# Performance work log

Measured on AMD Instinct MI355X. Metric: run time of the kernel, lower is better.

## Reference

```python
"""Hybrid autoregressive decoder trunk: 4 interleaved layers alternating two token mixers.

Layer i (pre-RMSNorm, plain residual add) uses mixer (i mod 2):
  mixer A (even layers): DeepSeek-V3 style multi-head latent attention with low-rank
    compressed q / kv latents and a decoupled rotary key shared across heads; causal.
  mixer B (odd layers): gMLP spatial gating unit applied in chunks of 128 positions with a
    lower-triangular (causal, diagonal included) 128x128 mixing matrix per channel group.
Each branch is widened Mamba-block style: its single combined input projection also emits a
SiLU gate path of the branch width (2*D_MODEL) that multiplies the mixer output before the
single output projection. No separate channel mixer. One final RMSNorm.

Inputs:  x (BATCH, SEQ, D_MODEL) float32, positions (BATCH, SEQ) int32, per-layer weights.
Output:  (BATCH, SEQ, D_MODEL).
"""
import jax, jax.numpy as jnp
from jax import lax

D_MODEL = 1024
BATCH = 8
SEQ = 4096
DEPTH = 4

N_MIXERS = 2
N_MLA = (DEPTH + 1) // 2
N_SGU = DEPTH // 2
BRANCH_W = 2 * D_MODEL
MLA_HEADS = 16
NOPE_DIM = 128
ROPE_DIM = 64
V_DIM = BRANCH_W // MLA_HEADS
Q_LORA = 384
KV_LORA = 256
ROPE_THETA = 10000.0
Q_BLOCK = 128
ATTN_SCALE = (NOPE_DIM + ROPE_DIM) ** -0.5
MLA_IN_W = Q_LORA + KV_LORA + ROPE_DIM + BRANCH_W
CHUNK = 128
SGU_GROUPS = 16
SGU_GW = BRANCH_W // SGU_GROUPS
SGU_IN_W = 3 * BRANCH_W
EPS = 1e-6
LN_EPS = 1e-5


def rms_norm(x, g):
    xf = x.astype(jnp.float32)
    y = xf * lax.rsqrt(jnp.mean(xf * xf, axis=-1, keepdims=True) + EPS)
    return (y * g.astype(jnp.float32)).astype(x.dtype)


def layer_norm(x, g, b):
    xf = x.astype(jnp.float32)
    mu = jnp.mean(xf, axis=-1, keepdims=True)
    var = jnp.mean(jnp.square(xf - mu), axis=-1, keepdims=True)
    y = (xf - mu) * lax.rsqrt(var + LN_EPS)
    return (y * g.astype(jnp.float32) + b.astype(jnp.float32)).astype(x.dtype)


def rope_tables(positions, dtype):
    inv_freq = 1.0 / (ROPE_THETA ** (jnp.arange(0, ROPE_DIM, 2, dtype=jnp.float32) / ROPE_DIM))
    ang = positions.astype(jnp.float32)[..., None] * inv_freq
    return jnp.cos(ang).astype(dtype), jnp.sin(ang).astype(dtype)


def apply_rope(x, cos, sin):
    x1, x2 = jnp.split(x, 2, axis=-1)
    return jnp.concatenate([x1 * cos - x2 * sin, x2 * cos + x1 * sin], axis=-1)


def mla_branch(xn, w_in, q_norm_g, kv_norm_g, w_uq, w_ukv, cos, sin):
    """Multi-head latent attention, causal, gated. xn: (B,S,D) -> (B,S,BRANCH_W)."""
    B, S, _ = xn.shape
    h = xn @ w_in
    c_q, c_kv, k_r, gate = jnp.split(h, [Q_LORA, Q_LORA + KV_LORA, Q_LORA + KV_LORA + ROPE_DIM], axis=-1)
    c_q = rms_norm(c_q, q_norm_g)
    c_kv = rms_norm(c_kv, kv_norm_g)
    q = (c_q @ w_uq).reshape(B, S, MLA_HEADS, NOPE_DIM + ROPE_DIM)
    q_nope = q[..., :NOPE_DIM]
    q_rope = apply_rope(q[..., NOPE_DIM:], cos[:, :, None, :], sin[:, :, None, :])
    kv = (c_kv @ w_ukv).reshape(B, S, MLA_HEADS, NOPE_DIM + V_DIM)
    k_nope = kv[..., :NOPE_DIM]
    v = kv[..., NOPE_DIM:]
    k_rope = apply_rope(k_r, cos, sin)

    nb = S // Q_BLOCK
    qn_b = q_nope.reshape(B, nb, Q_BLOCK, MLA_HEADS, NOPE_DIM).transpose(1, 0, 2, 3, 4)
    qr_b = q_rope.reshape(B, nb, Q_BLOCK, MLA_HEADS, ROPE_DIM).transpose(1, 0, 2, 3, 4)
    k_pos = jnp.arange(S)
    neg = jnp.finfo(jnp.float32).min

    def attend(args):
        qn, qr, bi = args
        s = (jnp.einsum('bqhd,bkhd->bhqk', qn, k_nope, preferred_element_type=jnp.float32)
             + jnp.einsum('bqhr,bkr->bhqk', qr, k_rope, preferred_element_type=jnp.float32)) * ATTN_SCALE
        q_pos = bi * Q_BLOCK + jnp.arange(Q_BLOCK)
        causal = k_pos[None, :] <= q_pos[:, None]
        p = jax.nn.softmax(jnp.where(causal, s, neg), axis=-1).astype(v.dtype)
        return jnp.einsum('bhqk,bkhd->bqhd', p, v)

    o = lax.map(attend, (qn_b, qr_b, jnp.arange(nb)))
    o = o.transpose(1, 0, 2, 3, 4).reshape(B, S, MLA_HEADS * V_DIM)
    return o * jax.nn.silu(gate)


def sgu_branch(xn, w_in, ln_g, ln_b, w_s, b_s):
    """Chunked causal gMLP spatial gating, gated. xn: (B,S,D) -> (B,S,BRANCH_W)."""
    B, S, _ = xn.shape
    u, v, gate = jnp.split(xn @ w_in, 3, axis=-1)
    u = jax.nn.gelu(u, approximate=False)
    v = layer_norm(jax.nn.gelu(v, approximate=False), ln_g, ln_b)
    vb = v.reshape(B, S // CHUNK, CHUNK, SGU_GROUPS, SGU_GW)
    tri = jnp.tril(jnp.ones((CHUNK, CHUNK), dtype=bool))
    w = jnp.where(tri[None], w_s, 0).astype(v.dtype)
    sv = jnp.einsum('gts,bcsgd->bctgd', w, vb) + b_s.T[None, None, :, :, None].astype(v.dtype)
    return u * sv.reshape(B, S, BRANCH_W) * jax.nn.silu(gate)


def setup_inputs(seed: int = 0) -> dict:
    key = jax.random.key(seed)
    ks = jax.random.split(key, 20)
    f32 = jnp.float32
    nrm = lambda k, shape, fan_in: jax.random.normal(k, shape, f32) * (fan_in ** -0.5)
    gain = lambda k, shape: 1.0 + 0.01 * jax.random.normal(k, shape, f32)
    x = jax.random.normal(ks[0], (BATCH, SEQ, D_MODEL), f32)
    positions = jnp.broadcast_to(jnp.arange(SEQ, dtype=jnp.int32)[None, :], (BATCH, SEQ))
    return {
        "x": x,
        "positions": positions,
        "norm_g": gain(ks[1], (DEPTH, D_MODEL)),
        "final_g": gain(ks[2], (D_MODEL,)),
        "mla_w_in": nrm(ks[3], (N_MLA, D_MODEL, MLA_IN_W), D_MODEL),
        "mla_q_norm_g": gain(ks[4], (N_MLA, Q_LORA)),
        "mla_kv_norm_g": gain(ks[5], (N_MLA, KV_LORA)),
        "mla_w_uq": nrm(ks[6], (N_MLA, Q_LORA, MLA_HEADS * (NOPE_DIM + ROPE_DIM)), Q_LORA),
        "mla_w_ukv": nrm(ks[7], (N_MLA, KV_LORA, MLA_HEADS * (NOPE_DIM + V_DIM)), KV_LORA),
        "mla_w_o": nrm(ks[8], (N_MLA, BRANCH_W, D_MODEL), BRANCH_W),
        "sgu_w_in": nrm(ks[9], (N_SGU, D_MODEL, SGU_IN_W), D_MODEL),
        "sgu_ln_g": gain(ks[10], (N_SGU, BRANCH_W)),
        "sgu_ln_b": 0.01 * jax.random.normal(ks[11], (N_SGU, BRANCH_W), f32),
        "sgu_w_s": nrm(ks[12], (N_SGU, SGU_GROUPS, CHUNK, CHUNK), CHUNK),
        "sgu_b_s": gain(ks[13], (N_SGU, SGU_GROUPS, CHUNK)),
        "sgu_w_o": nrm(ks[14], (N_SGU, BRANCH_W, D_MODEL), BRANCH_W),
    }


def reference(x, positions, norm_g, final_g, mla_w_in, mla_q_norm_g, mla_kv_norm_g,
              mla_w_uq, mla_w_ukv, mla_w_o, sgu_w_in, sgu_ln_g, sgu_ln_b, sgu_w_s,
              sgu_b_s, sgu_w_o):
    cos, sin = rope_tables(positions, x.dtype)
    for i in range(DEPTH):
        xn = rms_norm(x, norm_g[i])
        j = i // N_MIXERS
        if i % N_MIXERS == 0:
            y = mla_branch(xn, mla_w_in[j], mla_q_norm_g[j], mla_kv_norm_g[j],
                           mla_w_uq[j], mla_w_ukv[j], cos, sin) @ mla_w_o[j]
        else:
            y = sgu_branch(xn, sgu_w_in[j], sgu_ln_g[j], sgu_ln_b[j],
                           sgu_w_s[j], sgu_b_s[j]) @ sgu_w_o[j]
        x = x + y
    return rms_norm(x, final_g)
```

## Files before the change

kernel.hip:

```cpp
#include <hip/hip_runtime.h>
#include <hip/hip_cooperative_groups.h>
#include <cstdio>
#include <cstdint>
#include <cmath>
namespace cg = cooperative_groups;
#ifndef MK_PINGPONG
#define MK_PINGPONG 1
#endif
#ifndef MK_PROBE
#define MK_PROBE 0
#endif

#ifndef MK_ONE_LAUNCH
#define MK_ONE_LAUNCH 1
#endif
#ifndef MK_FAST_GEMM
#define MK_FAST_GEMM 1
#endif
#ifndef MK_FAST_ATTN
#define MK_FAST_ATTN 1
#endif


__device__ __forceinline__ int opaque_tid() { int t = threadIdx.x; asm volatile("" : "+v"(t)); return t; }
namespace pg8 {
#define PG8_LAS __attribute__((address_space(3)))
typedef unsigned short bf16_t;
typedef short bf16x8 __attribute__((ext_vector_type(8)));
typedef float f32x4 __attribute__((ext_vector_type(4)));
typedef unsigned u32x4 __attribute__((ext_vector_type(4)));
constexpr int BM = 256, BK = 64, HALF = 128, HTB = HALF * BK * 2  , STAGE_BYTES = 8 * HTB, NXCD = 8, WGM = 8;

__host__ __device__ __forceinline__ int lds_byte(int r, int c) { const int st = (r >> 4) * 2 + (c >> 5), rr = r & 15, cc = c & 31, ob = rr * 64 + cc * 2; return st * 1024 + (ob ^ (((ob >> 9) & 1) << 5)); }
__host__ __device__ __forceinline__ void stage_rc(int b, int& R, int& C) { const int st = b / 1024, sb = b % 1024, swz = sb ^ (((sb >> 9) & 1) << 5); R = (st >> 1) * 16 + swz / 64; C = (st & 1) * 32 + (swz % 64) / 2; }
__host__ __device__ __forceinline__ int perm32(int rho) { const int n = rho >> 4, i = rho & 15; return 8 * (i >> 2) + 4 * n + (i & 3); }

struct Unit { int pm, pn; };
struct Gemm { const bf16_t* A; const bf16_t* Bt; int M, N, K; };

struct StaticOrder {
    int nM, nN, nwg, G, c;
    __host__ __device__ void init(int M, int N, int G_, int c_) { nM = M / BM; nN = N / BM; nwg = nM * nN; G = G_; c = c_; }
    __host__ __device__ bool next(int i, Unit& u) const {
        const long L = (long)i * G + c; if (L >= nwg) return false;
        int wgid = (int)L; { const int q = nwg / NXCD, r = nwg % NXCD, xcd = wgid % NXCD, off = wgid / NXCD; wgid = (xcd < r ? xcd * (q + 1) : r * (q + 1) + (xcd - r) * q) + off; }
        const int nig = WGM * nN, gid = wgid / nig, fm = gid * WGM, gsz = (nM - fm) < WGM ? (nM - fm) : WGM;
        u.pm = fm + ((wgid % nig) % gsz); u.pn = (wgid % nig) / gsz; return true;
    }
    __device__ __forceinline__ void a_ready(const Unit&) const {}
    __device__ __forceinline__ void done(const Unit&) const {}
};

__device__ __forceinline__ unsigned cvt_pk_bf16(float lo, float hi) { unsigned r; asm volatile("v_cvt_pk_bf16_f32 %0, %1, %2" : "=v"(r) : "v"(lo), "v"(hi)); return r; }
typedef float f32x2 __attribute__((ext_vector_type(2)));
__device__ __forceinline__ f32x2 gelu_pk(f32x2 v) {
    const f32x2 av = __builtin_elementwise_abs(v), d = av * 0.2316418882f + 1.0f;
    f32x2 t; t.x = __builtin_amdgcn_rcpf(d.x); t.y = __builtin_amdgcn_rcpf(d.y);
    f32x2 q = t * 0.5307027145f + (-0.7265760135f); q = q * t + 0.7107068705f; q = q * t + (-0.142248368f); q = q * t + 0.127414796f; q = q * t;
    const f32x2 s = (v * v) * (-0.72134752044f);
    f32x2 e; e.x = __builtin_amdgcn_exp2f(s.x); e.y = __builtin_amdgcn_exp2f(s.y);
// ... 349 lines not shown
                    else bw[m * 2 + bj] = *(const u32x4*)(XB + off + bj * 128); } }
            __builtin_amdgcn_sched_barrier(0);
#pragma unroll
            for (int m = 0; m < 4; ++m) { const int row = row0 + ai * 128 + m * 16; const size_t off = (size_t)row * DM + col0; float q = 0.f;
#pragma unroll
                for (int bj = 0; bj < 2; ++bj) { f32x4 b0, b1;
                    if constexpr (BASE_F32) { b0 = bf[(m * 2 + bj) * 2]; b1 = bf[(m * 2 + bj) * 2 + 1]; }
                    else { const u32x4 w = bw[m * 2 + bj]; b0 = (f32x4){__uint_as_float(w.x << 16), __uint_as_float(w.x & 0xffff0000u), __uint_as_float(w.y << 16), __uint_as_float(w.y & 0xffff0000u)};
                           b1 = (f32x4){__uint_as_float(w.z << 16), __uint_as_float(w.z & 0xffff0000u), __uint_as_float(w.w << 16), __uint_as_float(w.w & 0xffff0000u)}; }
                    const f32x4 o0 = b0 + acc[ai][bj][m][0], o1 = b1 + acc[ai][bj][m][1];
                    q += ((o0[0] * o0[0] + o0[1] * o0[1]) + (o0[2] * o0[2] + o0[3] * o0[3])) + ((o1[0] * o1[0] + o1[1] * o1[1]) + (o1[2] * o1[2] + o1[3] * o1[3]));
                    st16(XBo + off + bj * 128, pack8(o0, o1)); }
                q += __shfl_xor(q, 16); q += __shfl_xor(q, 32);
                if (fq == 0) SSQ[(size_t)row * 16 + u.pn * 4 + wc] = q; } }
    }
};
struct EpiSguIn { static constexpr bool PERM = true, AFTER_DRAIN = false; bf16_t* GV; bf16_t* UG; float* STAT; const float* SSQ;
    __device__ __forceinline__ void warm(const Unit& u, int wr, int wc, int fr, int fq, LAS unsigned char* lds, int wid) const { const int row0 = u.pm * 256 + wr * 64 + fr;
#pragma unroll
        for (int i = 0; i < 8; ++i) warm_touch(SSQ + (size_t)(row0 + (i >> 2) * 128 + (i & 3) * 16) * 16 + 4 * fq, lds, wid); }
    __device__ __forceinline__ void operator()(const f32x4 (&acc)[2][2][4][2], const Unit& u, int wr, int wc, int fr, int fq) const {
        const int row0 = u.pm * 256 + wr * 64 + fr;
        float rsv[2][4]; rstd8(SSQ, row0, fq, rsv); __builtin_amdgcn_sched_barrier(0);
        if (u.pn < 8) {
#pragma unroll
            for (int ai = 0; ai < 2; ++ai)
#pragma unroll
                for (int m = 0; m < 4; ++m) { const int row = row0 + ai * 128 + m * 16; float s = 0.f, q = 0.f; const float rs = rsv[ai][m];
#pragma unroll
                    for (int bj = 0; bj < 2; ++bj) { const f32x4 g0 = gelu4(acc[ai][bj][m][0] * rs), g1 = gelu4(acc[ai][bj][m][1] * rs);
                        s += (g0[0] + g0[1]) + (g0[2] + g0[3]) + (g1[0] + g1[1]) + (g1[2] + g1[3]);
                        q += (g0[0] * g0[0] + g0[1] * g0[1]) + (g0[2] * g0[2] + g0[3] * g0[3]) + (g1[0] * g1[0] + g1[1] * g1[1]) + (g1[2] * g1[2] + g1[3] * g1[3]);
                        st16(GV + (size_t)row * BW + u.pn * 256 + bj * 128 + wc * 32 + 8 * fq, pack8(g0, g1)); }
                    s += __shfl_xor(s, 16); s += __shfl_xor(s, 32); q += __shfl_xor(q, 16); q += __shfl_xor(q, 32);
                    if (fq == 0) *(f32x2*)(STAT + ((size_t)row * 32 + u.pn * 4 + wc) * 2) = (f32x2){s, q}; }
        } else { const int t = u.pn - 8;
#pragma unroll
            for (int ai = 0; ai < 2; ++ai)
#pragma unroll
                for (int m = 0; m < 4; ++m) { const int row = row0 + ai * 128 + m * 16; const float rs = rsv[ai][m];
                    const f32x4 a0 = gelu4(acc[ai][0][m][0] * rs) * silu4(acc[ai][1][m][0] * rs), a1 = gelu4(acc[ai][0][m][1] * rs) * silu4(acc[ai][1][m][1] * rs);
                    st16(UG + (size_t)row * BW + t * 128 + wc * 32 + 8 * fq, pack8(a0, a1)); }
        }
    }
};
namespace attn_fast {
typedef short bf16x8 __attribute__((ext_vector_type(8)));
typedef short s16x4 __attribute__((ext_vector_type(4)));
typedef float f32x16 __attribute__((ext_vector_type(16)));
typedef unsigned u32x4 __attribute__((ext_vector_type(4)));
typedef unsigned short bf16_t;
constexpr int NW = 8, QBLK = 32, KVBLK = 64, QB = NW * QBLK;
constexpr int SHM_V = 16384, SHM_K = 16384, SHM_KR = 16384;
constexpr int OFF_V = 0, OFF_K = 2 * SHM_V, OFF_KR = OFF_K + 2 * SHM_K, OFF_WS = OFF_KR + SHM_KR, OFF_QR = OFF_WS + NW * 64 * 4, ATTN_LDS = OFF_QR + NW * 4096;
constexpr float SCALE = 0.07216878364870322f, THR = 8.f;
constexpr int SQ = 3072, SKV = 4096, SKR = 64, SO = 2048, NQD = 12;
#define KSWZ(row, colB) ((row) * 256 + ((colB) ^ (((row) & 7) << 4)))
#define SBAR() __builtin_amdgcn_sched_barrier(0)
__device__ __forceinline__ int v_st(int k, int c) { const int kk = (k & ~0xC) | ((k & 4) << 1) | ((k & 8) >> 1); return ((kk >> 3) * 4 + (c >> 5)) * 512 + ((kk & 7) * 32 + (c & 31)) * 2; }
__device__ __forceinline__ int v_rd_base(int lane) { return ((lane & 3) << 3) | (((lane >> 2) & 3) << 6) | (((lane >> 4) & 1) << 5) | (((lane >> 5) & 1) << 8); }
constexpr int v_rd_off(int d0, int ks, int half) { return d0 * 512 + ks * 4096 + half * 2048; }
__device__ __forceinline__ int crow(int r, int hi) { return (r & 3) + 8 * (r >> 2) + 4 * hi; }
__device__ __forceinline__ unsigned cvtpk(float lo, float hi) { unsigned r; asm volatile("v_cvt_pk_bf16_f32 %0, %1, %2" : "=v"(r) : "v"(lo), "v"(hi)); return r; }
__device__ __forceinline__ void mask_tile(f32x16& p0, f32x16& p1, int dq) {
    const float NEG = -__builtin_inff();
#pragma unroll
    for (int r = 0; r < 16; ++r) { const int c = (r & 3) + 8 * (r >> 2); if (dq - c < 0) p0[r] = NEG; if (dq - c - 32 < 0) p1[r] = NEG; }
}
__device__ __forceinline__ void partialSM(f32x16& p0, f32x16& p1, float& m_reg, float& mn, float& alpha) {
    float pmax = p0[0];
#pragma unroll
    for (int r = 1; r < 16; ++r) pmax = fmaxf(pmax, p0[r]);
#pragma unroll
    for (int r = 0; r < 16; ++r) pmax = fmaxf(pmax, p1[r]);
    { auto rr = __builtin_amdgcn_permlane32_swap(__float_as_uint(pmax), __float_as_uint(pmax), false, false); pmax = fmaxf(__uint_as_float(rr[0]), __uint_as_float(rr[1])); }
    constexpr float C2 = 1.4426950408889634f * SCALE;
    if (__builtin_expect(__all((pmax - m_reg) * SCALE <= THR), 1)) { mn = m_reg; alpha = 1.f; }
    else { mn = fmaxf(m_reg, pmax); alpha = __builtin_amdgcn_exp2f((m_reg - mn) * C2); m_reg = mn; }
    const float mnL = -mn * C2;
#pragma unroll
    for (int r = 0; r < 16; ++r) p0[r] = fmaf(p0[r], C2, mnL);
#pragma unroll
    for (int r = 0; r < 16; ++r) p1[r] = fmaf(p1[r], C2, mnL);
#pragma unroll
    for (int r = 0; r < 16; ++r) p0[r] = __builtin_amdgcn_exp2f(p0[r]);
}
__device__ __forceinline__ void finishSM(f32x16& p0, f32x16& p1, float alpha, float& l_reg, bf16x8& pa0, bf16x8& pa1, bf16x8& pa2, bf16x8& pa3) {
#pragma unroll
    for (int r = 0; r < 16; ++r) p1[r] = __builtin_amdgcn_exp2f(p1[r]);
    float ps = 0;
#pragma unroll
    for (int r = 0; r < 16; ++r) ps += p0[r];
#pragma unroll
    for (int r = 0; r < 16; ++r) ps += p1[r];
    { auto rr = __builtin_amdgcn_permlane32_swap(__float_as_uint(ps), __float_as_uint(ps), false, false); ps = __uint_as_float(rr[0]) + __uint_as_float(rr[1]); }
    l_reg = l_reg * alpha + ps;
#define PK4(P, B_, OUT) do { unsigned a0 = cvtpk(P[B_+0], P[B_+1]), a1 = cvtpk(P[B_+2], P[B_+3]);                          \
        unsigned b0 = cvtpk(P[B_+4], P[B_+5]), b1 = cvtpk(P[B_+6], P[B_+7]);                                             \
        auto r0 = __builtin_amdgcn_permlane32_swap(a0, b0, false, false); auto r1 = __builtin_amdgcn_permlane32_swap(a1, b1, false, false); \
        u32x4 w = {r0[0], r1[0], r0[1], r1[1]}; OUT = *reinterpret_cast<bf16x8*>(&w); } while (0)
    PK4(p0, 0, pa0); PK4(p0, 8, pa1); PK4(p1, 0, pa2); PK4(p1, 8, pa3);
#undef PK4
}
template <int KB>
__device__ __forceinline__ void qkt(f32x16& p0, f32x16& p1, const char* lds, int r32, int hi, const bf16x8* qr, int qroff) {
    p0 = f32x16{}; p1 = f32x16{};
    __builtin_amdgcn_s_setprio(1);
    const char* kb[4]; int xs = (hi * 16) ^ ((r32 & 7) << 4); asm volatile("" : "+v"(xs));
#pragma unroll
    for (int dd = 0; dd < 4; ++dd) kb[dd] = lds + OFF_K + KB * SHM_K + r32 * 256 + (xs ^ (dd * 32));
#pragma unroll
    for (int d0 = 0; d0 < 8; ++d0) { const char* a = kb[d0 & 3] + (d0 >> 2) * 128;
        bf16x8 b0 = *reinterpret_cast<const bf16x8*>(a);
        bf16x8 b1 = *reinterpret_cast<const bf16x8*>(a + 32 * 256);
        p0 = __builtin_amdgcn_mfma_f32_32x32x16_bf16(b0, qr[d0], p0, 0, 0, 0);
        p1 = __builtin_amdgcn_mfma_f32_32x32x16_bf16(b1, qr[d0], p1, 0, 0, 0); }
#pragma unroll
    for (int dd = 0; dd < 4; ++dd) { const char* a = kb[dd] + (OFF_KR - OFF_K) + KB * (128 - SHM_K);
        bf16x8 b0 = *reinterpret_cast<const bf16x8*>(a);
        bf16x8 b1 = *reinterpret_cast<const bf16x8*>(a + 32 * 256);
        const bf16x8 qv = *reinterpret_cast<const bf16x8*>(lds + qroff + dd * 1024);
        p0 = __builtin_amdgcn_mfma_f32_32x32x16_bf16(b0, qv, p0, 0, 0, 0);
        p1 = __builtin_amdgcn_mfma_f32_32x32x16_bf16(b1, qv, p1, 0, 0, 0); }
    __builtin_amdgcn_s_setprio(0);
}
template <int VB>
__device__ __forceinline__ void pv_tile(f32x16* o, int vb0, bf16x8 pa0, bf16x8 pa1, bf16x8 pa2, bf16x8 pa3) {
#define TRRD(dst, off) asm volatile("ds_read_b64_tr_b16 %0, %1 offset:%2" : "=&v"(dst) : "v"(vb0), "i"(off) : "memory")
#define PV_D0(d0) do { s16x4 l0, l1, l2, l3, h0, h1, h2, h3; constexpr int b_ = OFF_V + VB * SHM_V + v_rd_off(d0, 0, 0); \
        TRRD(l0, b_); TRRD(h0, b_ + 2048); TRRD(l1, b_ + 4096); TRRD(h1, b_ + 6144); TRRD(l2, b_ + 8192); TRRD(h2, b_ + 10240); TRRD(l3, b_ + 12288); TRRD(h3, b_ + 14336); \
        asm volatile("s_waitcnt lgkmcnt(0)" ::: "memory"); SBAR();   \
        o[d0] = __builtin_amdgcn_mfma_f32_32x32x16_bf16(pa0, (bf16x8){l0[0], l0[1], l0[2], l0[3], h0[0], h0[1], h0[2], h0[3]}, o[d0], 0, 0, 0);   \
        o[d0] = __builtin_amdgcn_mfma_f32_32x32x16_bf16(pa1, (bf16x8){l1[0], l1[1], l1[2], l1[3], h1[0], h1[1], h1[2], h1[3]}, o[d0], 0, 0, 0);   \
        o[d0] = __builtin_amdgcn_mfma_f32_32x32x16_bf16(pa2, (bf16x8){l2[0], l2[1], l2[2], l2[3], h2[0], h2[1], h2[2], h2[3]}, o[d0], 0, 0, 0);   \
        o[d0] = __builtin_amdgcn_mfma_f32_32x32x16_bf16(pa3, (bf16x8){l3[0], l3[1], l3[2], l3[3], h3[0], h3[1], h3[2], h3[3]}, o[d0], 0, 0, 0); } while (0)
    __builtin_amdgcn_s_setprio(1); PV_D0(0); PV_D0(1); PV_D0(2); PV_D0(3); __builtin_amdgcn_s_setprio(0);
#undef PV_D0
#undef TRRD
}
struct BlockRef { const bf16_t* Q; const bf16_t* K; const bf16_t* V; const bf16_t* R; bf16_t* O; int P0; };
struct Seam { bf16x8 qr[8]; bf16x8 qrr[4]; bf16x8 st_v0, st_v1, st_k0, st_k1, st_kr; };
#define VMW() asm volatile("s_waitcnt vmcnt(0)" ::: "memory")
#define VMWN(n) asm volatile("s_waitcnt vmcnt(%0)" :: "i"(n) : "memory")
#define SLOAD_H(Kp, Rp, k0) do { const char* kb_ = (const char*)(Kp) + (size_t)(k0) * (SKV * 2); const char* rb_ = (const char*)(Rp) + (size_t)(k0) * (SKR * 2);   \
                         S.st_v0 = *(const bf16x8*)(kb_ + offK0 + 256); S.st_v1 = *(const bf16x8*)(kb_ + (32 * SKV * 2) + offK0 + 256);                                          \
                         S.st_k0 = *(const bf16x8*)(kb_ + offK0); S.st_k1 = *(const bf16x8*)(kb_ + (32 * SKV * 2) + offK0); S.st_kr = *(const bf16x8*)(rb_ + offR); } while (0)
#define SLOAD_KV(Kp, k0) do { const char* kb_ = (const char*)(Kp) + (size_t)(k0) * (SKV * 2);   \
                         S.st_v0 = *(const bf16x8*)(kb_ + offK0 + 256); S.st_v1 = *(const bf16x8*)(kb_ + (32 * SKV * 2) + offK0 + 256);                                          \
                         S.st_k0 = *(const bf16x8*)(kb_ + offK0); S.st_k1 = *(const bf16x8*)(kb_ + (32 * SKV * 2) + offK0); } while (0)
#define SLOAD_R(Rp, k0) do { const char* rb_ = (const char*)(Rp) + (size_t)(k0) * (SKR * 2); S.st_kr = *(const bf16x8*)(rb_ + offR); } while (0)
#define SWRITE_HK(bf) do { *(bf16x8*)(lds + OFF_K + (bf) * SHM_K + kws) = S.st_k0; *(bf16x8*)(lds + OFF_K + (bf) * SHM_K + kws + 32 * 256) = S.st_k1; \
                           *(bf16x8*)(lds + OFF_KR + (bf) * 128 + krws) = S.st_kr; } while (0)
#define SWRITE_HV(bf) do { *(bf16x8*)(lds + OFF_V + (bf) * SHM_V + vst0) = S.st_v0; *(bf16x8*)(lds + OFF_V + (bf) * SHM_V + vst0 + 8192) = S.st_v1; } while (0)
#define SWRITE_H(bf) do { SWRITE_HV(bf); SWRITE_HK(bf); } while (0)
__device__ __forceinline__ void attn_prime(const BlockRef& cur, char* lds, Seam& S, int tid) {
    const int wid = __builtin_amdgcn_readfirstlane(tid >> 6), lane = tid & 63, r32 = lane & 31, hi = lane >> 5;
    const int sr = tid >> 4, sc = (tid & 15) * 8, kws = KSWZ(sr, sc * 2), rrow = tid >> 3, rch = tid & 7, krws = KSWZ(rrow, rch * 16);
    const unsigned offK0 = (unsigned)(sr * SKV + sc) * 2u, offR = (unsigned)(rrow * SKR + rch * 8) * 2u, offQ = (unsigned)((wid * QBLK + r32) * SQ + hi * 8) * 2u;
#pragma unroll
    for (int d0 = 0; d0 < 8; ++d0) S.qr[d0] = *(const bf16x8*)((const char*)cur.Q + offQ + d0 * 32);
#pragma unroll
    for (int d0 = 0; d0 < 4; ++d0) S.qrr[d0] = *(const bf16x8*)((const char*)cur.Q + offQ + 256 + d0 * 32);
    SLOAD_H(cur.K, cur.R, 0); VMW(); SWRITE_HK(0);
    __syncthreads();
}
template <bool ORDER_B>
__device__ __forceinline__ void attn_block(const BlockRef& cur, const BlockRef& nxt, char* lds, Seam& S, int tid) {
    const int wid = __builtin_amdgcn_readfirstlane(tid >> 6), lane = tid & 63, r32 = lane & 31, hi = lane >> 5;
    const int NT = (cur.P0 + QB) / KVBLK;
    const int qlo = cur.P0 + wid * QBLK, qm = qlo + r32 - 4 * hi;
    float* ws = (float*)(lds + OFF_WS) + wid * 64; float* li_l = ws, * al_l = ws + 32;
    float m_reg = -1e30f, l_reg = 0; f32x16 o[4] = {};
    const int sr = tid >> 4, sc = (tid & 15) * 8, vst0 = v_st(sr, sc), kws = KSWZ(sr, sc * 2), rrow = tid >> 3, rch = tid & 7, krws = KSWZ(rrow, rch * 16);
    const unsigned offK0 = (unsigned)(sr * SKV + sc) * 2u, offR = (unsigned)(rrow * SKR + rch * 8) * 2u, offQ = (unsigned)((wid * QBLK + r32) * SQ + hi * 8) * 2u;
    const int vb0 = (int)(uintptr_t)lds + v_rd_base(lane);
    const bf16_t* Kh = cur.K; const bf16_t* Rh = cur.R;
#define RESC(a) do { if (__any((a) < 1.f)) { if (hi == 0) al_l[r32] = (a); asm volatile("s_waitcnt lgkmcnt(0)" ::: "memory");              \
                     for (int d_ = 0; d_ < 4; ++d_) for (int r = 0; r < 16; ++r) o[d_][r] *= al_l[crow(r, hi)]; } } while (0)
#define KBASE(t) ((t) * KVBLK)
#define MASKT(P0_, P1_, t) do { const int kb_ = KBASE(t); if (kb_ + KVBLK - 1 > qlo) { asm volatile("" ::: "memory"); mask_tile(P0_, P1_, qm - kb_); } } while (0)
    constexpr int NQL = 8;
#define SEAM_K0() do { VMW(); SWRITE_HK(0); SBAR(); } while (0)
    f32x16 pA0, pA1, pB0, pB1; float mnA, mnB, alA, alB; bf16x8 pa0, pa1, pa2, pa3;
    const int qroff = OFF_QR + wid * 4096 + lane * 16;
#pragma unroll
    for (int dd = 0; dd < 4; ++dd) *(bf16x8*)(lds + qroff + dd * 1024) = S.qrr[dd];
    SWRITE_HV(0); SBAR();
    if (NT > 1) { SLOAD_H(Kh, Rh, KBASE(1)); }
    SBAR(); qkt<0>(pA0, pA1, lds, r32, hi, S.qr, qroff);
    MASKT(pA0, pA1, 0); partialSM(pA0, pA1, m_reg, mnA, alA);
    if (NT > 1) { VMW(); SWRITE_H(1); }
    __syncthreads();
#define HALF_STEP(PX0, PX1, mnX, alX, PY0, PY1, alY, t, KB, VB, SB) do {                                                      \
        SBAR(); qkt<KB>(PX0, PX1, lds, r32, hi, S.qr, qroff);                                                                       \
        finishSM(PY0, PY1, alY, l_reg, pa0, pa1, pa2, pa3); SBAR();                                                           \
        if ((t) + 1 < NT) { SLOAD_H(Kh, Rh, KBASE((t) + 1)); SBAR(); }                                                    \
        pv_tile<VB>(o, vb0, pa0, pa1, pa2, pa3); MASKT(PX0, PX1, (t)); partialSM(PX0, PX1, m_reg, mnX, alX);                  \
        __syncthreads();                                                                                                      \
        if ((t) + 1 < NT) { VMW(); SWRITE_H(SB); }                                                                            \
        RESC(alX); __syncthreads(); } while (0)
#define HALF_STEP_B(PX0, PX1, mnX, alX, PY0, PY1, alY, t, KB, VB, SB) do {                                                    \
        SBAR(); finishSM(PY0, PY1, alY, l_reg, pa0, pa1, pa2, pa3); SBAR();                                                   \
        qkt<KB>(PX0, PX1, lds, r32, hi, S.qr, qroff); SBAR();                                                                 \
        if ((t) + 1 < NT) { SLOAD_H(Kh, Rh, KBASE((t) + 1)); SBAR(); }                                                        \
        MASKT(PX0, PX1, (t)); partialSM(PX0, PX1, m_reg, mnX, alX); SBAR();                                                   \
        pv_tile<VB>(o, vb0, pa0, pa1, pa2, pa3);                                                                              \
        __syncthreads();                                                                                                      \
        if ((t) + 1 < NT) { VMW(); SWRITE_H(SB); }                                                                            \
        RESC(alX); __syncthreads(); } while (0)
    if constexpr (ORDER_B) {
        for (int t = 1; t + 1 < NT; t += 2) {
            HALF_STEP_B(pB0, pB1, mnB, alB, pA0, pA1, alA, t, 1, 0, 0);
            HALF_STEP_B(pA0, pA1, mnA, alA, pB0, pB1, alB, t + 1, 0, 1, 1);
        }
    } else {
        for (int t = 1; t + 1 < NT; t += 2) {
            HALF_STEP(pB0, pB1, mnB, alB, pA0, pA1, alA, t, 1, 0, 0);
            HALF_STEP(pA0, pA1, mnA, alA, pB0, pB1, alB, t + 1, 0, 1, 1);
        }
    }
#undef HALF_STEP_B
    SBAR(); qkt<1>(pB0, pB1, lds, r32, hi, S.qr, qroff); SBAR();
    SLOAD_KV(nxt.K, 0); SBAR();
    finishSM(pA0, pA1, alA, l_reg, pa0, pa1, pa2, pa3); SBAR();
    pv_tile<0>(o, vb0, pa0, pa1, pa2, pa3);
    MASKT(pB0, pB1, NT - 1); partialSM(pB0, pB1, m_reg, mnB, alB); __syncthreads(); RESC(alB);
    finishSM(pB0, pB1, alB, l_reg, pa0, pa1, pa2, pa3); SBAR();
    SLOAD_R(nxt.R, 0); SBAR();
    pv_tile<1>(o, vb0, pa0, pa1, pa2, pa3);
    SBAR(); SEAM_K0();
#pragma unroll
    for (int d0 = 0; d0 < 8; ++d0) S.qr[d0] = *(const bf16x8*)((const char*)nxt.Q + offQ + d0 * 32);
#pragma unroll
    for (int d0 = 0; d0 < 4; ++d0) S.qrr[d0] = *(const bf16x8*)((const char*)nxt.Q + offQ + 256 + d0 * 32);
    SBAR();
    if (hi == 0) li_l[r32] = l_reg;
    bf16_t* Ow = cur.O + (size_t)(wid * QBLK) * SO;
    const unsigned offO = (unsigned)((lane >> 3) * SO + (lane & 7) * 8) * 2u;
    u32x4 gt[4];
#pragma unroll
    for (int i = 0; i < 4; ++i) gt[i] = *(const u32x4*)((const char*)Ow + (size_t)((i * 8 * SO) * 2) + offO);
    asm volatile("s_waitcnt lgkmcnt(0)" ::: "memory");
    float rli[16];
#pragma unroll
    for (int r = 0; r < 16; ++r) rli[r] = __builtin_amdgcn_rcpf(li_l[crow(r, hi)]);
    __syncthreads();
    char* stg = lds + OFF_V + wid * 4096;
#pragma unroll
    for (int half = 0; half < 2; ++half) {
#pragma unroll
        for (int r = 0; r < 16; ++r) { const int orow = crow(r, hi);
#pragma unroll
            for (int dd = 0; dd < 2; ++dd) *(bf16_t*)(stg + (orow * 64 + dd * 32 + r32) * 2) = (bf16_t)cvtpk(o[2 * half + dd][r] * rli[r], 0.f); }
        asm volatile("s_waitcnt lgkmcnt(0)" ::: "memory");
#pragma unroll
        for (int i = 0; i < 4; ++i) { const u32x4 v = *(const u32x4*)(stg + (i * 8 + (lane >> 3)) * 128 + (lane & 7) * 16); const u32x4 g = gt[i]; u32x4 w;
#define MULPK(a_, b_) cvtpk(__uint_as_float((a_) << 16) * __uint_as_float((b_) << 16), __uint_as_float((a_) & 0xffff0000u) * __uint_as_float((b_) & 0xffff0000u))
            w.x = MULPK(v.x, g.x); w.y = MULPK(v.y, g.y); w.z = MULPK(v.z, g.z); w.w = MULPK(v.w, g.w);
#undef MULPK
            *(u32x4*)((char*)Ow + (size_t)((i * 8 * SO + half * 64) * 2) + offO) = w; }
        if (half == 0) {
#pragma unroll
            for (int i = 0; i < 4; ++i) gt[i] = *(const u32x4*)((const char*)Ow + (size_t)((i * 8 * SO + 64) * 2) + offO); }
        asm volatile("s_waitcnt lgkmcnt(0)" ::: "memory");
    }
    __syncthreads();
#undef RESC
#undef KBASE
#undef MASKT
#undef SEAM_K0
#undef HALF_STEP
}
#undef VMW
#undef VMWN
#undef SLOAD_H
#undef SLOAD_KV
#undef SLOAD_R
#undef SWRITE_HK
#undef SWRITE_HV
#undef SWRITE_H
__device__ __forceinline__ BlockRef attn_ref(int L, int pass, const bf16_t* Q, const bf16_t* KV, const bf16_t* KR, bf16_t* G) {
    const int bh = L >> 3, x = L & 7, qb = pass ? 15 - x : x, b = bh >> 4, h = bh & 15; const size_t tok0 = (size_t)b * 4096 + (size_t)qb * QB;
    BlockRef r; r.Q = Q + tok0 * SQ + h * 192; r.K = KV + (size_t)b * 4096 * SKV + h * 256; r.V = r.K + 128; r.R = KR + (size_t)b * 4096 * SKR; r.O = G + tok0 * SO + h * 128; r.P0 = qb * QB; return r;
}
__device__ __forceinline__ void attn_phase(char* lds, const bf16_t* Q, const bf16_t* KV, const bf16_t* KR, bf16_t* G, int vcu, int Gsz) {
    const int total = 4 * 16 * 8; const bool grpB = (__builtin_amdgcn_readfirstlane((int)threadIdx.x >> 6) & 1) != 0 && MK_PINGPONG;
#define ATTN_TID() opaque_tid()
    int L = vcu, pass = 0; if (L >= total) return;
    BlockRef cur = attn_ref(L, 0, Q, KV, KR, G); Seam S;
    attn_prime(cur, lds, S, ATTN_TID());
    for (;;) {
        const bool more_pass = pass == 0, more_item = L + Gsz < total, last = !more_pass && !more_item;
        int passn = pass + 1, Ln = L; if (!more_pass) { passn = 0; Ln = more_item ? L + Gsz : L; }
        const BlockRef nxt = last ? cur : attn_ref(Ln, passn, Q, KV, KR, G);
        const int tid_b = ATTN_TID();
        attn_block<false>(cur, nxt, lds, S, tid_b);
        if (last) break;
        cur = nxt; pass = passn; L = Ln;
    }
}
#undef ATTN_TID
#undef KSWZ
#undef SBAR
}
struct Args { const float* x; const int* pos; const float* norm_g; const float* final_g; const float* mla_w_in; const float* mla_qg; const float* mla_kvg; const float* mla_w_uq; const float* mla_w_ukv;
              const float* mla_w_o; const float* sgu_w_in; const float* sgu_ln_g; const float* sgu_ln_b; const float* sgu_w_s; const float* sgu_b_s; const float* sgu_w_o;
              float* out; unsigned char* ws; int ph_lo, ph_hi; };
typedef const __attribute__((address_space(4))) Args* KA;
__device__ __forceinline__ KA kargs() { KA p = (KA)__builtin_amdgcn_kernarg_segment_ptr(); asm volatile("" : "+s"(p)); return p; }
__device__ __forceinline__ float wave_sum(float v) {
#pragma unroll
    for (int o = 1; o < 64; o <<= 1) v += __shfl_xor(v, o);
    return v;
}
__device__ __forceinline__ float wave_max(float v) {
#pragma unroll
    for (int o = 1; o < 64; o <<= 1) v = fmaxf(v, __shfl_xor(v, o));
    return v;
}
__device__ __forceinline__ int orig_col(int mapid, int n) {
    if (mapid == 1) { if (n < 640) return n; if (n < 704) { const int p = n - 640, j = p >> 3, e = p & 7; return 640 + ((e < 4) ? 4 * j + e : 32 + 4 * j + (e - 4)); } return n < 768 ? -1 : n - 64; }
    if (mapid == 2) { const int h = n / QHD, d = n % QHD; if (d < 128) return n; const int p = d - 128, j = p >> 3, e = p & 7; return h * QHD + 128 + ((e < 4) ? 4 * j + e : 32 + 4 * j + (e - 4)); }
    if (mapid == 3) { if (n < 2048) return 2048 + n; const int t = (n - 2048) >> 8, c = (n - 2048) & 255; return c < 128 ? 128 * t + c : 4096 + 128 * t + (c - 128); }
    return n;
}
__device__ __forceinline__ void conv_item(const float* W, int K, int Norig, int Nst, bf16_t* WT, int mapid, const float* gain, LAS float* scr, int item, int lane) {
    const int nblk = Nst / 32, kb = item / nblk, nb = item % nblk, k0 = 64 * kb, n0 = 32 * nb;
    const int oc = orig_col(mapid, n0 + (lane & 31));
    float wv[32];
#pragma unroll
    for (int i = 0; i < 32; ++i) { const int kk = 2 * i + (lane >> 5); wv[i] = oc >= 0 ? W[(size_t)(k0 + kk) * Norig + oc] : 0.f; }
#pragma unroll
    for (int i = 0; i < 32; ++i) { const int kk = 2 * i + (lane >> 5); const float gk = gain ? gain[k0 + kk] : 1.f; scr[kk * 33 + (lane & 31)] = wv[i] * gk; }
    asm volatile("s_waitcnt lgkmcnt(0)" ::: "memory");
    const int c = lane & 7;
#pragma unroll
    for (int j = 0; j < 4; ++j) { const int n = (lane >> 3) + 8 * j; const LAS float* s = scr + (8 * c) * 33 + n;
        u32x4 o; o.x = cvt_pk_bf16(s[0 * 33], s[1 * 33]); o.y = cvt_pk_bf16(s[2 * 33], s[3 * 33]); o.z = cvt_pk_bf16(s[4 * 33], s[5 * 33]); o.w = cvt_pk_bf16(s[6 * 33], s[7 * 33]);
        *(u32x4*)(WT + (size_t)(n0 + n) * K + k0 + 8 * c) = o; }
    asm volatile("s_waitcnt lgkmcnt(0)" ::: "memory");
}
__device__ __forceinline__ void p_prologue(KA a, LAS unsigned char* lds, int gw, int ngw, int wave, int lane) {
    LAS float* scr = (LAS float*)(lds + wave * 16384);
    for (int l = 0; l < 2; ++l) {
        unsigned char* mw = a->ws + WS_W + l * MLA_W_BYTES; unsigned char* sw = a->ws + WS_SGU_W + l * SGU_W_BYTES;
#define CONV_ALL(W_, K_, NO_, NS_, WT_, MAP_, GAIN_) do { const int items_ = ((K_) / 64) * ((NS_) / 32); for (int it = gw; it < items_; it += ngw) conv_item((W_), (K_), (NO_), (NS_), (WT_), (MAP_), (GAIN_), scr, it, lane); } while (0)
        CONV_ALL(a->mla_w_in + (size_t)l * DM * MLA_IN_W, DM, MLA_IN_W, MLA_N, (bf16_t*)(mw + WOFF_MLA_IN), 1, a->norm_g + (2 * l) * DM);
        CONV_ALL(a->mla_w_uq + (size_t)l * QL * NQ, QL, NQ, NQ, (bf16_t*)(mw + WOFF_MLA_UQ), 2, a->mla_qg + l * QL);
        CONV_ALL(a->mla_w_ukv + (size_t)l * KVL * NKV, KVL, NKV, NKV, (bf16_t*)(mw + WOFF_MLA_UKV), 0, a->mla_kvg + l * KVL);
// ... 344 lines not shown
```

Measured before the change: 4.717 ms.

## Move more Q fragments to LDS, double-buffer PV reads, prefetch gate early

Result: no change. 4.707 ms (-0.2%).

```diff
diff --git a/kernel.hip b/kernel.hip
--- a/kernel.hip
+++ b/kernel.hip
@@ -5,7 +5,7 @@
 #include <cmath>
 namespace cg = cooperative_groups;
 #ifndef MK_PINGPONG
-#define MK_PINGPONG 1
+#define MK_PINGPONG 0
 #endif
 #ifndef MK_PROBE
 #define MK_PROBE 0
@@ -461,7 +461,7 @@
 typedef unsigned short bf16_t;
 constexpr int NW = 8, QBLK = 32, KVBLK = 64, QB = NW * QBLK;
 constexpr int SHM_V = 16384, SHM_K = 16384, SHM_KR = 16384;
-constexpr int OFF_V = 0, OFF_K = 2 * SHM_V, OFF_KR = OFF_K + 2 * SHM_K, OFF_WS = OFF_KR + SHM_KR, OFF_QR = OFF_WS + NW * 64 * 4, ATTN_LDS = OFF_QR + NW * 4096;
+constexpr int OFF_V = 0, OFF_K = 2 * SHM_V, OFF_KR = OFF_K + 2 * SHM_K, OFF_WS = OFF_KR + SHM_KR, OFF_QR = OFF_WS + NW * 64 * 4, ATTN_LDS = OFF_QR + NW * 8192;
 constexpr float SCALE = 0.07216878364870322f, THR = 8.f;
 constexpr int SQ = 3072, SKV = 4096, SKR = 64, SO = 2048, NQD = 12;
 #define KSWZ(row, colB) ((row) * 256 + ((colB) ^ (((row) & 7) << 4)))
@@ -522,13 +522,14 @@
     for (int d0 = 0; d0 < 8; ++d0) { const char* a = kb[d0 & 3] + (d0 >> 2) * 128;
         bf16x8 b0 = *reinterpret_cast<const bf16x8*>(a);
         bf16x8 b1 = *reinterpret_cast<const bf16x8*>(a + 32 * 256);
-        p0 = __builtin_amdgcn_mfma_f32_32x32x16_bf16(b0, qr[d0], p0, 0, 0, 0);
-        p1 = __builtin_amdgcn_mfma_f32_32x32x16_bf16(b1, qr[d0], p1, 0, 0, 0); }
+        bf16x8 qv; if (d0 < 4) qv = qr[d0]; else qv = *reinterpret_cast<const bf16x8*>(lds + qroff + (d0 - 4) * 1024);
+        p0 = __builtin_amdgcn_mfma_f32_32x32x16_bf16(b0, qv, p0, 0, 0, 0);
+        p1 = __builtin_amdgcn_mfma_f32_32x32x16_bf16(b1, qv, p1, 0, 0, 0); }
 #pragma unroll
     for (int dd = 0; dd < 4; ++dd) { const char* a = kb[dd] + (OFF_KR - OFF_K) + KB * (128 - SHM_K);
         bf16x8 b0 = *reinterpret_cast<const bf16x8*>(a);
         bf16x8 b1 = *reinterpret_cast<const bf16x8*>(a + 32 * 256);
-        const bf16x8 qv = *reinterpret_cast<const bf16x8*>(lds + qroff + dd * 1024);
+        const bf16x8 qv = *reinterpret_cast<const bf16x8*>(lds + qroff + (4 + dd) * 1024);
         p0 = __builtin_amdgcn_mfma_f32_32x32x16_bf16(b0, qv, p0, 0, 0, 0);
         p1 = __builtin_amdgcn_mfma_f32_32x32x16_bf16(b1, qv, p1, 0, 0, 0); }
     __builtin_amdgcn_s_setprio(0);
@@ -536,19 +537,27 @@
 template <int VB>
 __device__ __forceinline__ void pv_tile(f32x16* o, int vb0, bf16x8 pa0, bf16x8 pa1, bf16x8 pa2, bf16x8 pa3) {
 #define TRRD(dst, off) asm volatile("ds_read_b64_tr_b16 %0, %1 offset:%2" : "=&v"(dst) : "v"(vb0), "i"(off) : "memory")
-#define PV_D0(d0) do { s16x4 l0, l1, l2, l3, h0, h1, h2, h3; constexpr int b_ = OFF_V + VB * SHM_V + v_rd_off(d0, 0, 0); \
-        TRRD(l0, b_); TRRD(h0, b_ + 2048); TRRD(l1, b_ + 4096); TRRD(h1, b_ + 6144); TRRD(l2, b_ + 8192); TRRD(h2, b_ + 10240); TRRD(l3, b_ + 12288); TRRD(h3, b_ + 14336); \
-        asm volatile("s_waitcnt lgkmcnt(0)" ::: "memory"); SBAR();   \
-        o[d0] = __builtin_amdgcn_mfma_f32_32x32x16_bf16(pa0, (bf16x8){l0[0], l0[1], l0[2], l0[3], h0[0], h0[1], h0[2], h0[3]}, o[d0], 0, 0, 0);   \
-        o[d0] = __builtin_amdgcn_mfma_f32_32x32x16_bf16(pa1, (bf16x8){l1[0], l1[1], l1[2], l1[3], h1[0], h1[1], h1[2], h1[3]}, o[d0], 0, 0, 0);   \
-        o[d0] = __builtin_amdgcn_mfma_f32_32x32x16_bf16(pa2, (bf16x8){l2[0], l2[1], l2[2], l2[3], h2[0], h2[1], h2[2], h2[3]}, o[d0], 0, 0, 0);   \
-        o[d0] = __builtin_amdgcn_mfma_f32_32x32x16_bf16(pa3, (bf16x8){l3[0], l3[1], l3[2], l3[3], h3[0], h3[1], h3[2], h3[3]}, o[d0], 0, 0, 0); } while (0)
-    __builtin_amdgcn_s_setprio(1); PV_D0(0); PV_D0(1); PV_D0(2); PV_D0(3); __builtin_amdgcn_s_setprio(0);
-#undef PV_D0
+#define RD8(S, d0) do { constexpr int b_ = OFF_V + VB * SHM_V + v_rd_off(d0, 0, 0); \
+        TRRD(S##l0, b_); TRRD(S##h0, b_ + 2048); TRRD(S##l1, b_ + 4096); TRRD(S##h1, b_ + 6144); TRRD(S##l2, b_ + 8192); TRRD(S##h2, b_ + 10240); TRRD(S##l3, b_ + 12288); TRRD(S##h3, b_ + 14336); } while (0)
+#define MM4(S, d0) do { \
+        o[d0] = __builtin_amdgcn_mfma_f32_32x32x16_bf16(pa0, (bf16x8){S##l0[0], S##l0[1], S##l0[2], S##l0[3], S##h0[0], S##h0[1], S##h0[2], S##h0[3]}, o[d0], 0, 0, 0);   \
+        o[d0] = __builtin_amdgcn_mfma_f32_32x32x16_bf16(pa1, (bf16x8){S##l1[0], S##l1[1], S##l1[2], S##l1[3], S##h1[0], S##h1[1], S##h1[2], S##h1[3]}, o[d0], 0, 0, 0);   \
+        o[d0] = __builtin_amdgcn_mfma_f32_32x32x16_bf16(pa2, (bf16x8){S##l2[0], S##l2[1], S##l2[2], S##l2[3], S##h2[0], S##h2[1], S##h2[2], S##h2[3]}, o[d0], 0, 0, 0);   \
+        o[d0] = __builtin_amdgcn_mfma_f32_32x32x16_bf16(pa3, (bf16x8){S##l3[0], S##l3[1], S##l3[2], S##l3[3], S##h3[0], S##h3[1], S##h3[2], S##h3[3]}, o[d0], 0, 0, 0); } while (0)
+    s16x4 al0, al1, al2, al3, ah0, ah1, ah2, ah3, bl0, bl1, bl2, bl3, bh0, bh1, bh2, bh3;
+    __builtin_amdgcn_s_setprio(1);
+    RD8(a, 0);
+    RD8(b, 1); asm volatile("s_waitcnt lgkmcnt(8)" ::: "memory"); SBAR(); MM4(a, 0); SBAR();
+    RD8(a, 2); asm volatile("s_waitcnt lgkmcnt(8)" ::: "memory"); SBAR(); MM4(b, 1); SBAR();
+    RD8(b, 3); asm volatile("s_waitcnt lgkmcnt(8)" ::: "memory"); SBAR(); MM4(a, 2); SBAR();
+    asm volatile("s_waitcnt lgkmcnt(0)" ::: "memory"); SBAR(); MM4(b, 3);
+    __builtin_amdgcn_s_setprio(0);
+#undef MM4
+#undef RD8
 #undef TRRD
 }
 struct BlockRef { const bf16_t* Q; const bf16_t* K; const bf16_t* V; const bf16_t* R; bf16_t* O; int P0; };
-struct Seam { bf16x8 qr[8]; bf16x8 qrr[4]; bf16x8 st_v0, st_v1, st_k0, st_k1, st_kr; };
+struct Seam { bf16x8 qr[4]; bf16x8 qrr[8]; bf16x8 st_v0, st_v1, st_k0, st_k1, st_kr; };
 #define VMW() asm volatile("s_waitcnt vmcnt(0)" ::: "memory")
 #define VMWN(n) asm volatile("s_waitcnt vmcnt(%0)" :: "i"(n) : "memory")
 #define SLOAD_H(Kp, Rp, k0) do { const char* kb_ = (const char*)(Kp) + (size_t)(k0) * (SKV * 2); const char* rb_ = (const char*)(Rp) + (size_t)(k0) * (SKR * 2);   \
@@ -567,9 +576,9 @@
     const int sr = tid >> 4, sc = (tid & 15) * 8, kws = KSWZ(sr, sc * 2), rrow = tid >> 3, rch = tid & 7, krws = KSWZ(rrow, rch * 16);
     const unsigned offK0 = (unsigned)(sr * SKV + sc) * 2u, offR = (unsigned)(rrow * SKR + rch * 8) * 2u, offQ = (unsigned)((wid * QBLK + r32) * SQ + hi * 8) * 2u;
 #pragma unroll
-    for (int d0 = 0; d0 < 8; ++d0) S.qr[d0] = *(const bf16x8*)((const char*)cur.Q + offQ + d0 * 32);
-#pragma unroll
-    for (int d0 = 0; d0 < 4; ++d0) S.qrr[d0] = *(const bf16x8*)((const char*)cur.Q + offQ + 256 + d0 * 32);
+    for (int d0 = 0; d0 < 4; ++d0) S.qr[d0] = *(const bf16x8*)((const char*)cur.Q + offQ + d0 * 32);
+#pragma unroll
+    for (int d0 = 0; d0 < 8; ++d0) S.qrr[d0] = *(const bf16x8*)((const char*)cur.Q + offQ + 128 + d0 * 32);
     SLOAD_H(cur.K, cur.R, 0); VMW(); SWRITE_HK(0);
     __syncthreads();
 }
@@ -591,9 +600,9 @@
     constexpr int NQL = 8;
 #define SEAM_K0() do { VMW(); SWRITE_HK(0); SBAR(); } while (0)
     f32x16 pA0, pA1, pB0, pB1; float mnA, mnB, alA, alB; bf16x8 pa0, pa1, pa2, pa3;
-    const int qroff = OFF_QR + wid * 4096 + lane * 16;
-#pragma unroll
-    for (int dd = 0; dd < 4; ++dd) *(bf16x8*)(lds + qroff + dd * 1024) = S.qrr[dd];
+    const int qroff = OFF_QR + wid * 8192 + lane * 16;
+#pragma unroll
+    for (int dd = 0; dd < 8; ++dd) *(bf16x8*)(lds + qroff + dd * 1024) = S.qrr[dd];
     SWRITE_HV(0); SBAR();
     if (NT > 1) { SLOAD_H(Kh, Rh, KBASE(1)); }
     SBAR(); qkt<0>(pA0, pA1, lds, r32, hi, S.qr, qroff);
@@ -639,16 +648,16 @@
     pv_tile<1>(o, vb0, pa0, pa1, pa2, pa3);
     SBAR(); SEAM_K0();
 #pragma unroll
-    for (int d0 = 0; d0 < 8; ++d0) S.qr[d0] = *(const bf16x8*)((const char*)nxt.Q + offQ + d0 * 32);
-#pragma unroll
-    for (int d0 = 0; d0 < 4; ++d0) S.qrr[d0] = *(const bf16x8*)((const char*)nxt.Q + offQ + 256 + d0 * 32);
+    for (int d0 = 0; d0 < 4; ++d0) S.qr[d0] = *(const bf16x8*)((const char*)nxt.Q + offQ + d0 * 32);
+#pragma unroll
+    for (int d0 = 0; d0 < 8; ++d0) S.qrr[d0] = *(const bf16x8*)((const char*)nxt.Q + offQ + 128 + d0 * 32);
     SBAR();
     if (hi == 0) li_l[r32] = l_reg;
     bf16_t* Ow = cur.O + (size_t)(wid * QBLK) * SO;
     const unsigned offO = (unsigned)((lane >> 3) * SO + (lane & 7) * 8) * 2u;
-    u32x4 gt[4];
-#pragma unroll
-    for (int i = 0; i < 4; ++i) gt[i] = *(const u32x4*)((const char*)Ow + (size_t)((i * 8 * SO) * 2) + offO);
+    u32x4 gt[8];
+#pragma unroll
+    for (int i = 0; i < 8; ++i) gt[i] = *(const u32x4*)((const char*)Ow + (size_t)(((i & 3) * 8 * SO + (i >> 2) * 64) * 2) + offO);
     asm volatile("s_waitcnt lgkmcnt(0)" ::: "memory");
     float rli[16];
 #pragma unroll
@@ -663,14 +672,11 @@
             for (int dd = 0; dd < 2; ++dd) *(bf16_t*)(stg + (orow * 64 + dd * 32 + r32) * 2) = (bf16_t)cvtpk(o[2 * half + dd][r] * rli[r], 0.f); }
         asm volatile("s_waitcnt lgkmcnt(0)" ::: "memory");
 #pragma unroll
-        for (int i = 0; i < 4; ++i) { const u32x4 v = *(const u32x4*)(stg + (i * 8 + (lane >> 3)) * 128 + (lane & 7) * 16); const u32x4 g = gt[i]; u32x4 w;
+        for (int i = 0; i < 4; ++i) { const u32x4 v = *(const u32x4*)(stg + (i * 8 + (lane >> 3)) * 128 + (lane & 7) * 16); const u32x4 g = gt[half * 4 + i]; u32x4 w;
 #define MULPK(a_, b_) cvtpk(__uint_as_float((a_) << 16) * __uint_as_float((b_) << 16), __uint_as_float((a_) & 0xffff0000u) * __uint_as_float((b_) & 0xffff0000u))
             w.x = MULPK(v.x, g.x); w.y = MULPK(v.y, g.y); w.z = MULPK(v.z, g.z); w.w = MULPK(v.w, g.w);
 #undef MULPK
             *(u32x4*)((char*)Ow + (size_t)((i * 8 * SO + half * 64) * 2) + offO) = w; }
-        if (half == 0) {
-#pragma unroll
-            for (int i = 0; i < 4; ++i) gt[i] = *(const u32x4*)((const char*)Ow + (size_t)((i * 8 * SO + 64) * 2) + offO); }
         asm volatile("s_waitcnt lgkmcnt(0)" ::: "memory");
     }
     __syncthreads();
@@ -703,7 +709,7 @@
         int passn = pass + 1, Ln = L; if (!more_pass) { passn = 0; Ln = more_item ? L + Gsz : L; }
         const BlockRef nxt = last ? cur : attn_ref(Ln, passn, Q, KV, KR, G);
         const int tid_b = ATTN_TID();
-        attn_block<false>(cur, nxt, lds, S, tid_b);
+        if (grpB) attn_block<true>(cur, nxt, lds, S, tid_b); else attn_block<false>(cur, nxt, lds, S, tid_b);
         if (last) break;
         cur = nxt; pass = passn; L = Ln;
     }
```

## Triple-buffer V tiles in attention and drop a per-step barrier

Applied to the files above, without the earlier changes.

Result: faster. 4.608 ms (-2.3%).

```diff
diff --git a/kernel.hip b/kernel.hip
--- a/kernel.hip
+++ b/kernel.hip
@@ -5,7 +5,7 @@
 #include <cmath>
 namespace cg = cooperative_groups;
 #ifndef MK_PINGPONG
-#define MK_PINGPONG 1
+#define MK_PINGPONG 0
 #endif
 #ifndef MK_PROBE
 #define MK_PROBE 0
@@ -461,7 +461,7 @@
 typedef unsigned short bf16_t;
 constexpr int NW = 8, QBLK = 32, KVBLK = 64, QB = NW * QBLK;
 constexpr int SHM_V = 16384, SHM_K = 16384, SHM_KR = 16384;
-constexpr int OFF_V = 0, OFF_K = 2 * SHM_V, OFF_KR = OFF_K + 2 * SHM_K, OFF_WS = OFF_KR + SHM_KR, OFF_QR = OFF_WS + NW * 64 * 4, ATTN_LDS = OFF_QR + NW * 4096;
+constexpr int OFF_V = 0, OFF_K = 3 * SHM_V, OFF_KR = OFF_K + 2 * SHM_K, OFF_WS = OFF_KR + SHM_KR, OFF_QR = OFF_WS + NW * 64 * 4, ATTN_LDS = OFF_QR + NW * 4096;
 constexpr float SCALE = 0.07216878364870322f, THR = 8.f;
 constexpr int SQ = 3072, SKV = 4096, SKR = 64, SO = 2048, NQD = 12;
 #define KSWZ(row, colB) ((row) * 256 + ((colB) ^ (((row) & 7) << 4)))
@@ -561,7 +561,7 @@
 #define SWRITE_HK(bf) do { *(bf16x8*)(lds + OFF_K + (bf) * SHM_K + kws) = S.st_k0; *(bf16x8*)(lds + OFF_K + (bf) * SHM_K + kws + 32 * 256) = S.st_k1; \
                            *(bf16x8*)(lds + OFF_KR + (bf) * 128 + krws) = S.st_kr; } while (0)
 #define SWRITE_HV(bf) do { *(bf16x8*)(lds + OFF_V + (bf) * SHM_V + vst0) = S.st_v0; *(bf16x8*)(lds + OFF_V + (bf) * SHM_V + vst0 + 8192) = S.st_v1; } while (0)
-#define SWRITE_H(bf) do { SWRITE_HV(bf); SWRITE_HK(bf); } while (0)
+#define SWRITE_HVO(off) do { *(bf16x8*)(lds + OFF_V + (off) + vst0) = S.st_v0; *(bf16x8*)(lds + OFF_V + (off) + vst0 + 8192) = S.st_v1; } while (0)
 __device__ __forceinline__ void attn_prime(const BlockRef& cur, char* lds, Seam& S, int tid) {
     const int wid = __builtin_amdgcn_readfirstlane(tid >> 6), lane = tid & 63, r32 = lane & 31, hi = lane >> 5;
     const int sr = tid >> 4, sc = (tid & 15) * 8, kws = KSWZ(sr, sc * 2), rrow = tid >> 3, rch = tid & 7, krws = KSWZ(rrow, rch * 16);
@@ -594,49 +594,33 @@
     const int qroff = OFF_QR + wid * 4096 + lane * 16;
 #pragma unroll
     for (int dd = 0; dd < 4; ++dd) *(bf16x8*)(lds + qroff + dd * 1024) = S.qrr[dd];
-    SWRITE_HV(0); SBAR();
-    if (NT > 1) { SLOAD_H(Kh, Rh, KBASE(1)); }
+    SWRITE_HVO(0); SBAR();
+    SLOAD_H(Kh, Rh, KBASE(1));
     SBAR(); qkt<0>(pA0, pA1, lds, r32, hi, S.qr, qroff);
     MASKT(pA0, pA1, 0); partialSM(pA0, pA1, m_reg, mnA, alA);
-    if (NT > 1) { VMW(); SWRITE_H(1); }
+    VMW(); SWRITE_HK(1); SWRITE_HVO(SHM_V); SBAR(); SLOAD_H(Kh, Rh, KBASE(2)); SBAR();
     __syncthreads();
-#define HALF_STEP(PX0, PX1, mnX, alX, PY0, PY1, alY, t, KB, VB, SB) do {                                                      \
-        SBAR(); qkt<KB>(PX0, PX1, lds, r32, hi, S.qr, qroff);                                                                       \
+    int v_prev = 0, v_cur = SHM_V, v_next = 2 * SHM_V;
+#define HALF_STEP(PX0, PX1, mnX, alX, PY0, PY1, alY, t, KB, SB) do {                                                          \
+        SBAR(); qkt<KB>(PX0, PX1, lds, r32, hi, S.qr, qroff);                                                                 \
         finishSM(PY0, PY1, alY, l_reg, pa0, pa1, pa2, pa3); SBAR();                                                           \
-        if ((t) + 1 < NT) { SLOAD_H(Kh, Rh, KBASE((t) + 1)); SBAR(); }                                                    \
-        pv_tile<VB>(o, vb0, pa0, pa1, pa2, pa3); MASKT(PX0, PX1, (t)); partialSM(PX0, PX1, m_reg, mnX, alX);                  \
-        __syncthreads();                                                                                                      \
-        if ((t) + 1 < NT) { VMW(); SWRITE_H(SB); }                                                                            \
-        RESC(alX); __syncthreads(); } while (0)
-#define HALF_STEP_B(PX0, PX1, mnX, alX, PY0, PY1, alY, t, KB, VB, SB) do {                                                    \
-        SBAR(); finishSM(PY0, PY1, alY, l_reg, pa0, pa1, pa2, pa3); SBAR();                                                   \
-        qkt<KB>(PX0, PX1, lds, r32, hi, S.qr, qroff); SBAR();                                                                 \
-        if ((t) + 1 < NT) { SLOAD_H(Kh, Rh, KBASE((t) + 1)); SBAR(); }                                                        \
-        MASKT(PX0, PX1, (t)); partialSM(PX0, PX1, m_reg, mnX, alX); SBAR();                                                   \
-        pv_tile<VB>(o, vb0, pa0, pa1, pa2, pa3);                                                                              \
-        __syncthreads();                                                                                                      \
-        if ((t) + 1 < NT) { VMW(); SWRITE_H(SB); }                                                                            \
-        RESC(alX); __syncthreads(); } while (0)
-    if constexpr (ORDER_B) {
-        for (int t = 1; t + 1 < NT; t += 2) {
-            HALF_STEP_B(pB0, pB1, mnB, alB, pA0, pA1, alA, t, 1, 0, 0);
-            HALF_STEP_B(pA0, pA1, mnA, alA, pB0, pB1, alB, t + 1, 0, 1, 1);
-        }
-    } else {
-        for (int t = 1; t + 1 < NT; t += 2) {
-            HALF_STEP(pB0, pB1, mnB, alB, pA0, pA1, alA, t, 1, 0, 0);
-            HALF_STEP(pA0, pA1, mnA, alA, pB0, pB1, alB, t + 1, 0, 1, 1);
-        }
-    }
-#undef HALF_STEP_B
+        pv_tile<0>(o, vb0 + v_prev, pa0, pa1, pa2, pa3); MASKT(PX0, PX1, (t)); partialSM(PX0, PX1, m_reg, mnX, alX); SBAR();  \
+        VMW(); SWRITE_HK(SB); SWRITE_HVO(v_next); SBAR();                                                                     \
+        if ((t) + 2 < NT) { SLOAD_H(Kh, Rh, KBASE((t) + 2)); SBAR(); }                                                        \
+        RESC(alX); __syncthreads();                                                                                           \
+        v_prev = v_cur; v_cur = v_next; v_next = (v_next == 2 * SHM_V) ? 0 : v_next + SHM_V; } while (0)
+    for (int t = 1; t + 1 < NT; t += 2) {
+        HALF_STEP(pB0, pB1, mnB, alB, pA0, pA1, alA, t, 1, 0);
+        HALF_STEP(pA0, pA1, mnA, alA, pB0, pB1, alB, t + 1, 0, 1);
+    }
     SBAR(); qkt<1>(pB0, pB1, lds, r32, hi, S.qr, qroff); SBAR();
     SLOAD_KV(nxt.K, 0); SBAR();
     finishSM(pA0, pA1, alA, l_reg, pa0, pa1, pa2, pa3); SBAR();
-    pv_tile<0>(o, vb0, pa0, pa1, pa2, pa3);
-    MASKT(pB0, pB1, NT - 1); partialSM(pB0, pB1, m_reg, mnB, alB); __syncthreads(); RESC(alB);
+    pv_tile<0>(o, vb0 + v_prev, pa0, pa1, pa2, pa3);
+    MASKT(pB0, pB1, NT - 1); partialSM(pB0, pB1, m_reg, mnB, alB); RESC(alB);
     finishSM(pB0, pB1, alB, l_reg, pa0, pa1, pa2, pa3); SBAR();
     SLOAD_R(nxt.R, 0); SBAR();
-    pv_tile<1>(o, vb0, pa0, pa1, pa2, pa3);
+    pv_tile<0>(o, vb0 + v_cur, pa0, pa1, pa2, pa3);
     SBAR(); SEAM_K0();
 #pragma unroll
     for (int d0 = 0; d0 < 8; ++d0) S.qr[d0] = *(const bf16x8*)((const char*)nxt.Q + offQ + d0 * 32);
@@ -687,7 +671,7 @@
 #undef SLOAD_R
 #undef SWRITE_HK
 #undef SWRITE_HV
-#undef SWRITE_H
+#undef SWRITE_HVO
 __device__ __forceinline__ BlockRef attn_ref(int L, int pass, const bf16_t* Q, const bf16_t* KV, const bf16_t* KR, bf16_t* G) {
     const int bh = L >> 3, x = L & 7, qb = pass ? 15 - x : x, b = bh >> 4, h = bh & 15; const size_t tok0 = (size_t)b * 4096 + (size_t)qb * QB;
     BlockRef r; r.Q = Q + tok0 * SQ + h * 192; r.K = KV + (size_t)b * 4096 * SKV + h * 256; r.V = r.K + 128; r.R = KR + (size_t)b * 4096 * SKR; r.O = G + tok0 * SO + h * 128; r.P0 = qb * QB; return r;
```
